# Performance work log

Hardware: AMD Instinct MI355X
Metric: run time of the kernel (lower is better)

## Reference

```python
"""Hybrid decoder layer (Hymba-style parallel head groups): stick-breaking attention heads and
HGRN2 gated linear recurrence heads share one combined input projection and one output
projection, followed by a SwiGLU FFN. Sixteen learned meta tokens are prepended (inside a
leading 128-position chunk padded in front) and dropped at the output.

Inputs:  x (BATCH, SEQ, D_MODEL) float32 plus parameters (see setup_inputs).
Output:  (BATCH, SEQ, D_MODEL).
"""
import jax, jax.numpy as jnp
from jax import lax
import numpy as np

D_MODEL = 1024
BATCH = 2
SEQ = 8192
DEPTH = 1

N_META = 16
BLOCK = 128
SB_HEADS = 8
SB_HEAD_DIM = 64
SB_WIDTH = SB_HEADS * SB_HEAD_DIM
HG_HEADS = 4
HG_EXPAND = 128
HG_HEAD_DIM = 128
HG_F_WIDTH = HG_HEADS * HG_EXPAND
HG_WIDTH = HG_HEADS * HG_HEAD_DIM
MIX_WIDTH = SB_WIDTH + HG_WIDTH
IN_WIDTH = 3 * SB_WIDTH + 2 * HG_F_WIDTH + 2 * HG_WIDTH
D_FF = -(-8 * D_MODEL // (3 * 256)) * 256
RMS_EPS = 1e-6


def rmsnorm(x, g):
    xf = x.astype(jnp.float32)
    y = xf * lax.rsqrt(jnp.mean(xf * xf, axis=-1, keepdims=True) + RMS_EPS)
    return (y * g.astype(jnp.float32)).astype(x.dtype)


def group_rmsnorm(o, g, n_heads):
    B, L, W = o.shape
    of = o.astype(jnp.float32).reshape(B, L, n_heads, W // n_heads)
    of = of * lax.rsqrt(jnp.mean(of * of, axis=-1, keepdims=True) + RMS_EPS)
    return of.reshape(B, L, W) * g.astype(jnp.float32)


def split_heads(a, n_heads):
    B, L, W = a.shape
    return a.reshape(B, L, n_heads, W // n_heads).transpose(0, 2, 1, 3)


def merge_heads(a):
    B, H, L, d = a.shape
    return a.transpose(0, 2, 1, 3).reshape(B, L, H * d)


def stick_breaking_attention(q, k, v, key_valid):
    """q,k,v: (B,H,L,d); key_valid: (L,) bool. Strictly causal stick-breaking weights
    A[t,s] = sigmoid(z_ts) * prod_{s<j<t} (1 - sigmoid(z_tj)), evaluated in log space,
    swept over 128-query blocks."""
    B, H, L, Dh = q.shape
    nb = L // BLOCK
    scale = Dh ** -0.5
    q_blocks = q.reshape(B, H, nb, BLOCK, Dh).transpose(2, 0, 1, 3, 4)
    key_pos = jnp.arange(L)

    def one_block(args):
        blk, qb = args
        q_pos = blk * BLOCK + jnp.arange(BLOCK)
        z = jnp.einsum('bhqd,bhkd->bhqk', qb, k).astype(jnp.float32) * scale
        visible = (key_pos[None, :] < q_pos[:, None]) & key_valid[None, :]
        log_beta = jax.nn.log_sigmoid(z)
        log_one_minus = jnp.where(visible, jax.nn.log_sigmoid(-z), 0.0)
        later = lax.cumsum(log_one_minus, axis=3, reverse=True) - log_one_minus
        w = jnp.where(visible, jnp.exp(log_beta + later), 0.0)
        return jnp.einsum('bhqk,bhkd->bhqd', w.astype(v.dtype), v)

    out = lax.map(one_block, (jnp.arange(nb), q_blocks))
    return out.transpose(1, 2, 0, 3, 4).reshape(B, H, L, Dh)


def hgrn2_chunkwise(q, k, v, log_f):
    """q,k,log_f: (B,H,L,Dk); v: (B,H,L,Dv). S_t = diag(f_t) S_{t-1} + k_t v_t^T,
    o_t = S_t^T q_t, computed chunk by chunk (chunk = BLOCK) with a carried state."""
    B, H, L, Dk = q.shape
    Dv = v.shape[-1]
    nc = L // BLOCK

    def to_chunks(a):
        return a.astype(jnp.float32).reshape(B, H, nc, BLOCK, a.shape[-1]).transpose(2, 0, 1, 3, 4)

    causal = jnp.tril(jnp.ones((BLOCK, BLOCK), dtype=bool))

    def step(S, inp):
        qc, kc, vc, gc = inp
        b = jnp.cumsum(gc, axis=2)
        diff = b[:, :, :, None, :] - b[:, :, None, :, :]
        decay = jnp.exp(jnp.where(causal[:, :, None], diff, -jnp.inf))
        scores = jnp.einsum('bhtsk,bhsk->bhts', qc[:, :, :, None, :] * decay, kc)
        o = (jnp.einsum('bhts,bhsv->bhtv', scores, vc)
             + jnp.einsum('bhtk,bhkv->bhtv', qc * jnp.exp(b), S))
        b_last = b[:, :, -1:, :]
        S = (S * jnp.exp(b_last[:, :, 0, :, None])
             + jnp.einsum('bhsk,bhsv->bhkv', kc * jnp.exp(b_last - b), vc))
        return S, o

    S0 = jnp.zeros((B, H, Dk, Dv), jnp.float32)
    _, o = lax.scan(step, S0, (to_chunks(q), to_chunks(k), to_chunks(v), to_chunks(log_f)))
    return o.transpose(1, 2, 0, 3, 4).reshape(B, H, L, Dv)


def hybrid_layer(h, key_valid, lower_bound, norm1_g, w_in, sb_norm_g, hg_norm_g, w_out,
                 norm2_g, w_gate, w_up, w_down):
    dt = h.dtype
    u = rmsnorm(h, norm1_g)
    proj = u @ w_in
    cuts = np.cumsum([SB_WIDTH, SB_WIDTH, SB_WIDTH, HG_F_WIDTH, HG_F_WIDTH, HG_WIDTH])
    sb_q, sb_k, sb_v, hg_q, hg_f, hg_i, hg_g = jnp.split(proj, cuts, axis=-1)

    o_sb = stick_breaking_attention(split_heads(sb_q, SB_HEADS), split_heads(sb_k, SB_HEADS),
                                    split_heads(sb_v, SB_HEADS), key_valid)
    o_sb = group_rmsnorm(merge_heads(o_sb), sb_norm_g, SB_HEADS)

    lb = lower_bound.astype(jnp.float32)
    log_f = jnp.logaddexp(jnp.log(lb), jnp.log1p(-lb) + jax.nn.log_sigmoid(hg_f.astype(jnp.float32)))
    hg_k = -jnp.expm1(log_f)
    valid = key_valid[None, :, None]
    log_f = jnp.where(valid, log_f, 0.0)
    hg_k = jnp.where(valid, hg_k, 0.0)
    o_hg = hgrn2_chunkwise(split_heads(hg_q, HG_HEADS), split_heads(hg_k, HG_HEADS),
                           split_heads(hg_i, HG_HEADS), split_heads(log_f, HG_HEADS))
    o_hg = group_rmsnorm(merge_heads(o_hg), hg_norm_g, HG_HEADS) * jax.nn.silu(hg_g.astype(jnp.float32))

    mix = jnp.concatenate([o_sb, o_hg], axis=-1).astype(dt) @ w_out
    h = h + mix

    u2 = rmsnorm(h, norm2_g)
    ffn = (jax.nn.silu(u2 @ w_gate) * (u2 @ w_up)) @ w_down
    return h + ffn


def setup_inputs(seed: int = 0) -> dict:
    key = jax.random.key(seed)
    ks = jax.random.split(key, 16)
    f32 = jnp.float32
    nrm = lambda k, shape, s: jax.random.normal(k, shape, f32) * s
    return {
        "x": nrm(ks[0], (BATCH, SEQ, D_MODEL), 1.0),
        "meta_tokens": nrm(ks[1], (N_META, D_MODEL), 1.0),
        "norm1_g": 1.0 + nrm(ks[2], (DEPTH, D_MODEL), 0.02),
        "w_in": nrm(ks[3], (DEPTH, D_MODEL, IN_WIDTH), D_MODEL ** -0.5),
        "sb_norm_g": 1.0 + nrm(ks[4], (DEPTH, SB_WIDTH), 0.02),
        "hg_norm_g": 1.0 + nrm(ks[5], (DEPTH, HG_WIDTH), 0.02),
        "hg_lb_logits": nrm(ks[6], (DEPTH + 1, HG_F_WIDTH), 0.5),
        "w_out": nrm(ks[7], (DEPTH, MIX_WIDTH, D_MODEL), MIX_WIDTH ** -0.5),
        "norm2_g": 1.0 + nrm(ks[8], (DEPTH, D_MODEL), 0.02),
        "w_gate": nrm(ks[9], (DEPTH, D_MODEL, D_FF), D_MODEL ** -0.5),
        "w_up": nrm(ks[10], (DEPTH, D_MODEL, D_FF), D_MODEL ** -0.5),
        "w_down": nrm(ks[11], (DEPTH, D_FF, D_MODEL), D_FF ** -0.5),
        "final_norm_g": 1.0 + nrm(ks[12], (D_MODEL,), 0.02),
    }


def reference(x, meta_tokens, norm1_g, w_in, sb_norm_g, hg_norm_g, hg_lb_logits, w_out,
              norm2_g, w_gate, w_up, w_down, final_norm_g):
    B = x.shape[0]
    pad = jnp.zeros((B, BLOCK - N_META, D_MODEL), x.dtype)
    meta = jnp.broadcast_to(meta_tokens.astype(x.dtype)[None], (B, N_META, D_MODEL))
    h = jnp.concatenate([pad, meta, x], axis=1)
    L = h.shape[1]
    key_valid = jnp.arange(L) >= (BLOCK - N_META)
    lower_bounds = jnp.cumsum(jax.nn.softmax(hg_lb_logits.astype(jnp.float32), axis=0), axis=0)
    for layer in range(DEPTH):
        h = hybrid_layer(h, key_valid, lower_bounds[layer], norm1_g[layer], w_in[layer],
                         sb_norm_g[layer], hg_norm_g[layer], w_out[layer], norm2_g[layer],
                         w_gate[layer], w_up[layer], w_down[layer])
    h = rmsnorm(h, final_norm_g)
    return h[:, BLOCK:, :]
```

## Files before the change

kernel.hip:

```cpp
#include <hip/hip_runtime.h>
#include <hip/hip_cooperative_groups.h>
#include <cstdio>
#include <cstdint>
namespace cg = cooperative_groups;
namespace pg8 {
#define PG8_LAS __attribute__((address_space(3)))
typedef unsigned short bf16_t;
typedef short bf16x8 __attribute__((ext_vector_type(8)));
typedef float f32x4 __attribute__((ext_vector_type(4)));
typedef unsigned u32x4 __attribute__((ext_vector_type(4)));
constexpr int BM = 256, BK = 64, HALF = 128, HTB = HALF * BK * 2  , STAGE_BYTES = 8 * HTB, NXCD = 8, WGM = 8;

__host__ __device__ __forceinline__ int lds_byte(int r, int c) { const int st = (r >> 4) * 2 + (c >> 5), rr = r & 15, cc = c & 31, ob = rr * 64 + cc * 2; return st * 1024 + (ob ^ (((ob >> 9) & 1) << 5)); }
__host__ __device__ __forceinline__ void stage_rc(int b, int& R, int& C) { const int st = b / 1024, sb = b % 1024, swz = sb ^ (((sb >> 9) & 1) << 5); R = (st >> 1) * 16 + swz / 64; C = (st & 1) * 32 + (swz % 64) / 2; }
__host__ __device__ __forceinline__ int perm32(int rho) { const int n = rho >> 4, i = rho & 15; return 8 * (i >> 2) + 4 * n + (i & 3); }

struct Unit { int pm, pn; };
struct Gemm { const bf16_t* A; const bf16_t* Bt; int M, N, K; };

struct StaticOrder {
    int nM, nN, nwg, G, c, rep;
    __host__ __device__ void init(int M, int N, int G_, int c_) { nM = M / BM; nN = N / BM; nwg = nM * nN; G = G_; c = c_; rep = 1; }
    __host__ __device__ bool next(int i, Unit& u) const {
        const long L = (long)i * G + c; if (L >= (long)nwg * rep) return false;
        int wgid = (int)(L % nwg); { const int q = nwg / NXCD, r = nwg % NXCD, xcd = wgid % NXCD, off = wgid / NXCD; wgid = (xcd < r ? xcd * (q + 1) : r * (q + 1) + (xcd - r) * q) + off; }
        const int nig = WGM * nN, gid = wgid / nig, fm = gid * WGM, gsz = (nM - fm) < WGM ? (nM - fm) : WGM;
        u.pm = fm + ((wgid % nig) % gsz); u.pn = (wgid % nig) / gsz; return true;
    }
    __device__ __forceinline__ void a_ready(const Unit&) const {}
    __device__ __forceinline__ void done(const Unit&) const {}
};

__device__ __forceinline__ unsigned cvt_pk_bf16(float lo, float hi) { unsigned r; asm volatile("v_cvt_pk_bf16_f32 %0, %1, %2" : "=v"(r) : "v"(lo), "v"(hi)); return r; }
typedef float f32x2 __attribute__((ext_vector_type(2)));
typedef float f32x2_t __attribute__((ext_vector_type(2))); typedef __bf16 bf16x2_t __attribute__((ext_vector_type(2)));
__device__ __forceinline__ unsigned cvtpk(float lo, float hi) { f32x2_t v = {lo, hi}; bf16x2_t b = __builtin_convertvector(v, bf16x2_t); return __builtin_bit_cast(unsigned, b); }
typedef unsigned u32x2 __attribute__((ext_vector_type(2)));

struct EpiProj {
    static constexpr bool PERM = true, AFTER_DRAIN = false;
    bf16_t* proj; float* logf; const float* lbl;
    __device__ __forceinline__ void operator()(const f32x4 (&acc)[2][2][4][2], const Unit& u, int wr, int wc, int fr, int fq) const {
        const int row0 = u.pm * BM + wr * 64 + fr, colt = u.pn * BM, seg = colt >> 9;
        if (seg != 4) {
            const float sc = (seg == 0) ? 0.125f : 1.f;
            const int pc = (colt < 2048 ? colt : colt - 512) + wc * 32 + 8 * fq;
#pragma unroll
            for (int ai = 0; ai < 2; ++ai)
#pragma unroll
                for (int m = 0; m < 4; ++m) { bf16_t* rowp = proj + (size_t)(row0 + ai * HALF + m * 16) * 3072 + pc;
#pragma unroll
                    for (int bj = 0; bj < 2; ++bj) { const f32x4 v0 = acc[ai][bj][m][0] * sc, v1 = acc[ai][bj][m][1] * sc;
                        u32x4 w; w.x = cvtpk(v0[0], v0[1]); w.y = cvtpk(v0[2], v0[3]); w.z = cvtpk(v1[0], v1[1]); w.w = cvtpk(v1[2], v1[3]);
                        *(u32x4*)(rowp + bj * HALF) = w; } }
        } else {
            const int c0 = colt - 2048 + wc * 32 + 8 * fq;
            float oml[2][8];
#pragma unroll
            for (int bj = 0; bj < 2; ++bj)
#pragma unroll
                for (int e = 0; e < 8; ++e) { const int c = c0 + bj * HALF + e; oml[bj][e] = 1.0f / (1.0f + __expf(lbl[c] - lbl[512 + c])); }
#pragma unroll
            for (int ai = 0; ai < 2; ++ai)
#pragma unroll
                for (int m = 0; m < 4; ++m) { const int row = row0 + ai * HALF + m * 16; const bool valid = (row % 8320) >= 112; float* rowp = logf + (size_t)row * 512 + c0;
#pragma unroll
                    for (int bj = 0; bj < 2; ++bj)
#pragma unroll
                        for (int n = 0; n < 2; ++n) { f32x4 o;
#pragma unroll
                            for (int e = 0; e < 4; ++e) { const float f = acc[ai][bj][m][n][e]; const float k = oml[bj][4 * n + e] * __builtin_amdgcn_rcpf(1.0f + __expf(f)); o[e] = valid ? __logf(1.0f - k) : 0.f; }
                            *(f32x4*)(rowp + bj * HALF + 4 * n) = o; } }
        }
    }
};

struct EpiResid {
    static constexpr bool PERM = false, AFTER_DRAIN = true;
    const float* base; float* out; bf16_t* outb; float* ss;
    __device__ __forceinline__ void fused(f32x4 (&acc)[2][2][4][2], const Unit& u, int wr, int wc, int fr, int fq, PG8_LAS unsigned char* lds, int wid, int lane) const {
        PG8_LAS float* P = (PG8_LAS float*)lds;
        const int col0 = u.pn * BM + wc * 32 + 4 * fq;
#pragma unroll
        for (int ai = 0; ai < 2; ++ai) {
            f32x4 pre[4][2][2];
#pragma unroll
            for (int m = 0; m < 4; ++m) { const size_t off = (size_t)(u.pm * BM + ai * HALF + wr * 64 + m * 16 + fr) * 1024 + col0;
#pragma unroll
                for (int bj = 0; bj < 2; ++bj)
#pragma unroll
                    for (int n = 0; n < 2; ++n) pre[m][bj][n] = *(const f32x4*)(base + off + bj * HALF + n * 16); }
            asm volatile("" ::: "memory");
#pragma unroll
            for (int m = 0; m < 4; ++m) { const int r = ai * HALF + wr * 64 + m * 16 + fr; const size_t off = (size_t)(u.pm * BM + r) * 1024 + col0; float s = 0.f;
#pragma unroll
                for (int bj = 0; bj < 2; ++bj)
#pragma unroll
                    for (int n = 0; n < 2; ++n) { const f32x4 o = pre[m][bj][n] + acc[ai][bj][m][n];
                        if (out) *(f32x4*)(out + off + bj * HALF + n * 16) = o;
                        s += (o[0] * o[0] + o[1] * o[1]) + (o[2] * o[2] + o[3] * o[3]);
                        if (outb) { u32x2 w; w.x = cvtpk(o[0], o[1]); w.y = cvtpk(o[2], o[3]); *(u32x2*)(outb + off + bj * HALF + n * 16) = w; } }
                s += __shfl_xor(s, 16); s += __shfl_xor(s, 32);
                if (fq == 0) P[r * 4 + wc] = s; }
            asm volatile("" ::: "memory");
        }
        __syncthreads();
        const int tid = wid * 64 + lane;
        if (tid < 256) { const float t = (P[tid * 4 + 0] + P[tid * 4 + 1]) + (P[tid * 4 + 2] + P[tid * 4 + 3]); ss[(size_t)(u.pm * BM + tid) * 4 + u.pn] = t; }
    }
};

struct EpiSwiglu {
    static constexpr bool PERM = true, AFTER_DRAIN = false;
    bf16_t* hid; const float* ss;
    __device__ __forceinline__ void operator()(const f32x4 (&acc)[2][2][4][2], const Unit& u, int wr, int wc, int fr, int fq) const {
        const int row0 = u.pm * BM + wr * 64 + fr, col0 = u.pn * HALF + wc * 32 + 8 * fq;
#pragma unroll
        for (int ai = 0; ai < 2; ++ai)
#pragma unroll
            for (int m = 0; m < 4; ++m) { const int row = row0 + ai * HALF + m * 16; const f32x4 s4 = *(const f32x4*)(ss + (size_t)row * 4);
                const float rstd = __builtin_amdgcn_rsqf(((s4[0] + s4[1]) + (s4[2] + s4[3])) * (1.0f / 1024.0f) + 1e-6f);
                float a[8];
#pragma unroll
                for (int n = 0; n < 2; ++n)
#pragma unroll
                    for (int e = 0; e < 4; ++e) { const float g = acc[ai][0][m][n][e] * rstd, up = acc[ai][1][m][n][e] * rstd; a[4 * n + e] = g * __builtin_amdgcn_rcpf(1.0f + __expf(-g)) * up; }
                u32x4 w; w.x = cvtpk(a[0], a[1]); w.y = cvtpk(a[2], a[3]); w.z = cvtpk(a[4], a[5]); w.w = cvtpk(a[6], a[7]);
                *(u32x4*)(hid + (size_t)row * 2816 + col0) = w; }
// ... 266 lines not shown
    const size_t rbase = (m0 + tq * 32) * 512 + h * 128 + k;
    const float* lfp = LOGF + rbase;
#pragma unroll
    for (int i = 0; i < 32; ++i) { const float lf = lfp[(size_t)i * 512]; run += lf; pre[i] = run; kk[i] = 1.0f - __expf(lf); }
    tot[tq * 128 + k] = run;
    const bf16_t* qp = PROJ + (m0 + tq * 32) * PW + 1536 + h * 128 + k;
    float qv[32];
#pragma unroll
    for (int i = 0; i < 32; ++i) qv[i] = __uint_as_float((unsigned)qp[(size_t)i * PW] << 16);
    __syncthreads();
    float off = 0.f, blast = 0.f;
#pragma unroll
    for (int q = 0; q < 4; ++q) { const float t = tot[q * 128 + k]; if (q < tq) off += t; blast += t; }
    const float e0 = pre[15], e1 = pre[31];
    const float c0 = __expf(blast - off - e0), c1 = __expf(blast - off - e1);
    bf16_t *khp = KH + rbase, *qtp = QT + rbase, *qbp = QB + rbase;
#pragma unroll
    for (int i = 0; i < 32; i += 2) {
        const float aE = i < 16 ? e0 : e1, aB = i < 16 ? 0.f : e0, cE = i < 16 ? c0 : c1;
        const float kh0 = kk[i] * __expf(aE - pre[i]), kh1 = kk[i + 1] * __expf(aE - pre[i + 1]);
        const unsigned khw = cvtpk(kh0, kh1), qtw = cvtpk(qv[i] * __expf(pre[i] - aB), qv[i + 1] * __expf(pre[i + 1] - aB)), qbw = cvtpk(qv[i] * __expf(pre[i] + off), qv[i + 1] * __expf(pre[i + 1] + off));
        khp[(size_t)i * 512] = (bf16_t)(khw & 0xffffu); khp[(size_t)(i + 1) * 512] = (bf16_t)(khw >> 16);
        qtp[(size_t)i * 512] = (bf16_t)(qtw & 0xffffu); qtp[(size_t)(i + 1) * 512] = (bf16_t)(qtw >> 16);
        qbp[(size_t)i * 512] = (bf16_t)(qbw & 0xffffu); qbp[(size_t)(i + 1) * 512] = (bf16_t)(qbw >> 16);
        *(unsigned*)(kT + k * 136 + tq * 32 + i) = cvtpk(kh0 * cE, kh1 * cE); }
    DB[(size_t)unit * 1024 + (2 * tq) * 128 + k] = __expf(e0); DB[(size_t)unit * 1024 + (2 * tq + 1) * 128 + k] = __expf(e1 - e0);
    if (tq == 0) DEC[unit * 128 + k] = __expf(blast);
    __syncthreads();
    if (light) return;
    const int r = lane & 15, quad = lane >> 4;
    f32x4 acc[8];
#pragma unroll
    for (int vt = 0; vt < 8; ++vt) acc[vt] = (f32x4){0.f, 0.f, 0.f, 0.f};
#pragma unroll
    for (int ss = 0; ss < 4; ++ss) { const bf16x8 a = *(const bf16x8*)(kT + (16 * w + r) * 136 + 32 * ss + quad * 8);
#pragma unroll
        for (int vt = 0; vt < 8; ++vt) { const bf16x8 bb = *(const bf16x8*)(vT + (16 * vt + r) * 136 + 32 * ss + quad * 8); acc[vt] = __builtin_amdgcn_mfma_f32_16x16x32_bf16(a, bb, acc[vt], 0, 0, 0); } }
#pragma unroll
    for (int vt = 0; vt < 8; ++vt) { u32x2 o; o.x = cvtpk(acc[vt][0], acc[vt][1]); o.y = cvtpk(acc[vt][2], acc[vt][3]);
        *(u32x2*)(UT + (size_t)unit * 16384 + (16 * vt + r) * 128 + 16 * w + quad * 4) = o; }
    __syncthreads();
}

__device__ __forceinline__ void attn_unit(int au, const bf16_t* PROJ, const float* sbn, bf16_t* MIX, bf16_t* vl) {
    const int lane = threadIdx.x & 63, r32 = lane & 31, hh = lane >> 5;
    const int qt = au & 255, head = (au >> 8) & 7, b = au >> 11;
    const int q0 = 128 + 32 * qt; const size_t mb = (size_t)b * LP;
    const bf16_t* Qp = PROJ + (mb + q0 + r32) * PW + head * 64 + 8 * hh;
    bf16x8 qf[4];
#pragma unroll
    for (int ds = 0; ds < 4; ++ds) qf[ds] = *(const bf16x8*)(Qp + 16 * ds);
    f32x16 o0, o1;
#pragma unroll
    for (int i = 0; i < 16; ++i) { o0[i] = 0.f; o1[i] = 0.f; }
    float carry = 0.f; const int qpos = q0 + r32;
    const int prow = lane >> 3, pcol = (lane & 7) * 8;
    const bf16_t* Kbase = PROJ + (mb + r32) * PW + 512 + head * 64 + 8 * hh;
    const bf16_t* Vbase = PROJ + (mb + prow) * PW + 1024 + head * 64 + pcol;
    int kt = q0 >> 5;
    bf16x8 kn[4]; u32x4 vn[4];
#pragma unroll
    for (int ds = 0; ds < 4; ++ds) kn[ds] = *(const bf16x8*)(Kbase + (size_t)(32 * kt) * PW + 16 * ds);
#pragma unroll
    for (int i = 0; i < 4; ++i) vn[i] = *(const u32x4*)(Vbase + (size_t)(32 * kt + 8 * i) * PW);
    for (;;) {
        const int kv0 = 32 * kt; const bool more = kt > 3;
        bf16x8 kf[4];
#pragma unroll
        for (int ds = 0; ds < 4; ++ds) kf[ds] = kn[ds];
#pragma unroll
        for (int i = 0; i < 4; ++i) *(u32x4*)(vl + (prow + 8 * i) * 72 + pcol) = vn[i];
        asm volatile("" ::: "memory");
        if (more) {
#pragma unroll
            for (int ds = 0; ds < 4; ++ds) kn[ds] = *(const bf16x8*)(Kbase + (size_t)(kv0 - 32) * PW + 16 * ds);
#pragma unroll
            for (int i = 0; i < 4; ++i) vn[i] = *(const u32x4*)(Vbase + (size_t)(kv0 - 32 + 8 * i) * PW);
        }
        f32x16 x;
#pragma unroll
        for (int i = 0; i < 16; ++i) x[i] = 0.f;
#pragma unroll
        for (int ds = 0; ds < 4; ++ds) x = __builtin_amdgcn_mfma_f32_32x32x16_bf16(kf[ds], qf[ds], x, 0, 0, 0);
        float lb[16], lom[16], gs[4] = {0.f, 0.f, 0.f, 0.f}; unsigned vmask = 0u;
#pragma unroll
        for (int i = 0; i < 16; ++i) { const int kv = kv0 + (i & 3) + 8 * (i >> 2) + 4 * hh; const bool vis = (kv < qpos) && (kv >= 112);
            const float z = x[i]; const float l = fminf(z, 0.f) - __logf(1.0f + __expf(-fabsf(z)));
            lb[i] = l; lom[i] = vis ? (l - z) : 0.f; gs[i >> 2] += lom[i]; vmask |= vis ? (1u << i) : 0u; }
        float ps[4], T[4]; float run = 0.f;
#pragma unroll
        for (int g = 0; g < 4; ++g) ps[g] = __shfl_xor(gs[g], 32);
#pragma unroll
        for (int g = 3; g >= 0; --g) { T[g] = run + (hh == 0 ? ps[g] : 0.f); run += gs[g] + ps[g]; }
        float wv[16];
#pragma unroll
        for (int g = 0; g < 4; ++g) { float a = carry + T[g];
#pragma unroll
            for (int e = 3; e >= 0; --e) { const int i = 4 * g + e; wv[i] = ((vmask >> i) & 1u) ? __expf(lb[i] + a) : 0.f; a += lom[i]; } }
        carry += run;
        bf16x8 xs[2];
#pragma unroll
        for (int s = 0; s < 2; ++s) { u32x4 pw; pw.x = cvtpk(wv[8 * s], wv[8 * s + 1]); pw.y = cvtpk(wv[8 * s + 2], wv[8 * s + 3]); pw.z = cvtpk(wv[8 * s + 4], wv[8 * s + 5]); pw.w = cvtpk(wv[8 * s + 6], wv[8 * s + 7]);
            xs[s] = __builtin_bit_cast(bf16x8, pw); }
        const bf16_t* vp = vl + (4 * hh) * 72 + r32;
#pragma unroll
        for (int s = 0; s < 2; ++s) {
            bf16x8 va, vb;
#pragma unroll
            for (int j = 0; j < 8; ++j) { const bf16_t* p = vp + (16 * s + 8 * (j >> 2) + (j & 3)) * 72; va[j] = (short)p[0]; vb[j] = (short)p[32]; }
            o0 = __builtin_amdgcn_mfma_f32_32x32x16_bf16(va, xs[s], o0, 0, 0, 0);
            o1 = __builtin_amdgcn_mfma_f32_32x32x16_bf16(vb, xs[s], o1, 0, 0, 0);
        }
        asm volatile("" ::: "memory");
        if (!more || __all(carry < -105.0f)) break;
        --kt;
    }
    float ss = 0.f;
#pragma unroll
    for (int i = 0; i < 16; ++i) ss += o0[i] * o0[i] + o1[i] * o1[i];
    ss += __shfl_xor(ss, 32);
    const float rstd = 1.0f / sqrtf(ss * (1.0f / 64.0f) + EPS);
    bf16_t* orow = MIX + ((size_t)b * SEQ + q0 - 128 + r32) * D + head * 64;
#pragma unroll
    for (int g = 0; g < 4; ++g) { const int d0 = 8 * g + 4 * hh;
        const f32x4 g0 = *(const f32x4*)(sbn + head * 64 + d0), g1 = *(const f32x4*)(sbn + head * 64 + 32 + d0);
        u32x2 w0, w1;
        w0.x = cvtpk(o0[4 * g] * rstd * g0[0], o0[4 * g + 1] * rstd * g0[1]); w0.y = cvtpk(o0[4 * g + 2] * rstd * g0[2], o0[4 * g + 3] * rstd * g0[3]);
        w1.x = cvtpk(o1[4 * g] * rstd * g1[0], o1[4 * g + 1] * rstd * g1[1]); w1.y = cvtpk(o1[4 * g + 2] * rstd * g1[2], o1[4 * g + 3] * rstd * g1[3]);
        *(u32x2*)(orow + d0) = w0; *(u32x2*)(orow + 32 + d0) = w1; }
}

__device__ __forceinline__ void hg_out_stage(int bh, int c, const bf16_t* PROJ, const bf16_t* UT, const float* DEC, unsigned char* lds) {
    const int tid = threadIdx.x; const int b = bh >> 2, h = bh & 3;
    const size_t m0 = (size_t)b * LP + (size_t)c * 128;
    stage_vT(PROJ, m0, h, (bf16_t*)lds);
    bf16_t* sT = (bf16_t*)(lds + 34816);
    const int kc8 = (tid & 15) * 8, v0 = tid >> 4;
    float acc[4][8], prod[8];
#pragma unroll
    for (int j = 0; j < 8; ++j) { prod[j] = 1.0f;
#pragma unroll
        for (int ii = 0; ii < 4; ++ii) acc[ii][j] = 0.f; }
    for (int cp = c - 1; cp >= 0; --cp) {
        const size_t un = (size_t)(bh * 65 + cp);
        u32x4 e[4];
#pragma unroll
        for (int ii = 0; ii < 4; ++ii) e[ii] = *(const u32x4*)(UT + un * 16384 + (v0 + 32 * ii) * 128 + kc8);
        const f32x4 d0 = *(const f32x4*)(DEC + un * 128 + kc8), d1 = *(const f32x4*)(DEC + un * 128 + kc8 + 4);
#pragma unroll
        for (int ii = 0; ii < 4; ++ii)
#pragma unroll
            for (int j = 0; j < 4; ++j) { acc[ii][2 * j] += prod[2 * j] * bflo(e[ii][j]); acc[ii][2 * j + 1] += prod[2 * j + 1] * bfhi(e[ii][j]); }
        float mx = 0.f;
#pragma unroll
        for (int j = 0; j < 4; ++j) { prod[j] *= d0[j]; prod[4 + j] *= d1[j]; mx = fmaxf(mx, fmaxf(prod[j], prod[4 + j])); }
        if (__all(mx == 0.0f)) break;
    }
#pragma unroll
    for (int ii = 0; ii < 4; ++ii) { u32x4 w; w.x = cvtpk(acc[ii][0], acc[ii][1]); w.y = cvtpk(acc[ii][2], acc[ii][3]); w.z = cvtpk(acc[ii][4], acc[ii][5]); w.w = cvtpk(acc[ii][6], acc[ii][7]);
        *(u32x4*)(sT + (v0 + 32 * ii) * 136 + kc8) = w; }
}
__device__ __forceinline__ void hg_out_wave(int bh, int c, int i, const bf16_t* KH, const bf16_t* QT, const bf16_t* QB, const float* DB, const bf16_t* PROJ, const float* hgn, bf16_t* MIX, const unsigned char* lds) {
    const int lane = threadIdx.x & 63, r = lane & 15, quad = lane >> 4;
    const int b = bh >> 2, h = bh & 3, unit = bh * 65 + c;
    const size_t m0 = (size_t)b * LP + (size_t)c * 128;
    const bf16_t* vT = (const bf16_t*)lds; const bf16_t* sT = (const bf16_t*)(lds + 34816);
    const size_t mt = m0 + 16 * i + r; const int kc = h * 128 + quad * 8;
    const bf16_t* KHl = KH + (m0 + r) * 512 + kc;
    const float* DBl = DB + (size_t)unit * 1024 + quad * 8;
    bf16x8 qtl[4], qbr[4]; float g[4][8]; u32x4 khn[4]; f32x4 dn[4][2];
#pragma unroll
    for (int ks = 0; ks < 4; ++ks) { qtl[ks] = *(const bf16x8*)(QT + mt * 512 + kc + 32 * ks); qbr[ks] = *(const bf16x8*)(QB + mt * 512 + kc + 32 * ks);
        khn[ks] = *(const u32x4*)(KHl + (size_t)(16 * i) * 512 + 32 * ks);
        const float* dp = DBl + i * 128 + 32 * ks; dn[ks][0] = *(const f32x4*)dp; dn[ks][1] = *(const f32x4*)(dp + 4); }
    f32x4 o[8];
#pragma unroll
    for (int vt = 0; vt < 8; ++vt) o[vt] = (f32x4){0.f, 0.f, 0.f, 0.f};
    f32x4 scA = (f32x4){0.f, 0.f, 0.f, 0.f}, scB = scA; int jA = i;
    for (int jb = i; jb >= 0; --jb) {
        const int mode = (jb == i) ? 0 : ((jb == i - 1) ? 1 : 2);
        u32x4 kh[4];
#pragma unroll
        for (int ks = 0; ks < 4; ++ks) { kh[ks] = khn[ks];
            if (mode == 0) {
#pragma unroll
                for (int j = 0; j < 4; ++j) { g[ks][j] = __builtin_amdgcn_rcpf(fmaxf(dn[ks][0][j], 1e-30f)); g[ks][4 + j] = __builtin_amdgcn_rcpf(fmaxf(dn[ks][1][j], 1e-30f)); } }
            else if (mode == 2) {
#pragma unroll
                for (int j = 0; j < 4; ++j) { g[ks][j] *= dn[ks][0][j]; g[ks][4 + j] *= dn[ks][1][j]; } } }
        if (jb > 0) {
#pragma unroll
            for (int ks = 0; ks < 4; ++ks) { khn[ks] = *(const u32x4*)(KHl + (size_t)(16 * (jb - 1)) * 512 + 32 * ks);
                const float* dp = DBl + jb * 128 + 32 * ks; dn[ks][0] = *(const f32x4*)dp; dn[ks][1] = *(const f32x4*)(dp + 4); } }
        f32x4 sc = (f32x4){0.f, 0.f, 0.f, 0.f};
#pragma unroll
        for (int ks = 0; ks < 4; ++ks) { u32x4 t = kh[ks];
            if (mode != 1) {
#pragma unroll
                for (int j = 0; j < 4; ++j) t[j] = cvtpk(bflo(kh[ks][j]) * g[ks][2 * j], bfhi(kh[ks][j]) * g[ks][2 * j + 1]); }
            sc = __builtin_amdgcn_mfma_f32_16x16x32_bf16(__builtin_bit_cast(bf16x8, t), qtl[ks], sc, 0, 0, 0); }
        if (mode == 0) {
#pragma unroll
            for (int jj = 0; jj < 4; ++jj) if (quad * 4 + jj > r) sc[jj] = 0.f;
#pragma unroll
            for (int ks = 0; ks < 4; ++ks)
#pragma unroll
                for (int j = 0; j < 8; ++j) g[ks][j] = 1.0f; }
        const bool second = ((i - jb) & 1) != 0;
        if (!second) { scA = sc; jA = jb; scB = (f32x4){0.f, 0.f, 0.f, 0.f}; } else scB = sc;
        if (second || jb == 0) {
            u32x4 pp; pp.x = cvtpk(scA[0], scA[1]); pp.y = cvtpk(scA[2], scA[3]); pp.z = cvtpk(scB[0], scB[1]); pp.w = cvtpk(scB[2], scB[3]);
            const bf16x8 pf = __builtin_bit_cast(bf16x8, pp);
            const int cA = 16 * jA + quad * 4, cB = 16 * jb + quad * 4;
#pragma unroll
            for (int vt = 0; vt < 8; ++vt) { const bf16_t* vp = vT + (16 * vt + r) * 136;
                const u32x2 a0 = *(const u32x2*)(vp + cA), a1 = *(const u32x2*)(vp + cB); u32x4 av; av.x = a0.x; av.y = a0.y; av.z = a1.x; av.w = a1.y;
                o[vt] = __builtin_amdgcn_mfma_f32_16x16x32_bf16(__builtin_bit_cast(bf16x8, av), pf, o[vt], 0, 0, 0); }
        }
    }
#pragma unroll
    for (int ks = 0; ks < 4; ++ks)
#pragma unroll
        for (int vt = 0; vt < 8; ++vt) { const bf16x8 sf = *(const bf16x8*)(sT + (16 * vt + r) * 136 + 32 * ks + quad * 8); o[vt] = __builtin_amdgcn_mfma_f32_16x16x32_bf16(sf, qbr[ks], o[vt], 0, 0, 0); }
    float ss = 0.f;
#pragma unroll
    for (int vt = 0; vt < 8; ++vt) ss += (o[vt][0] * o[vt][0] + o[vt][1] * o[vt][1]) + (o[vt][2] * o[vt][2] + o[vt][3] * o[vt][3]);
    ss += __shfl_xor(ss, 16); ss += __shfl_xor(ss, 32);
    const float rstd = __builtin_amdgcn_rsqf(ss * (1.0f / 128.0f) + EPS);
    const bf16_t* gp = PROJ + mt * PW + 2560 + h * 128 + quad * 4;
    bf16_t* op = MIX + ((size_t)b * SEQ + (size_t)c * 128 - 128 + 16 * i + r) * D + 512 + h * 128 + quad * 4;
#pragma unroll
    for (int vt = 0; vt < 8; ++vt) { const u32x2 gw = *(const u32x2*)(gp + 16 * vt); const f32x4 gn = *(const f32x4*)(hgn + h * 128 + 16 * vt + quad * 4);
        const float g0 = bflo(gw.x), g1 = bfhi(gw.x), g2 = bflo(gw.y), g3 = bfhi(gw.y);
        u32x2 ow; ow.x = cvtpk(o[vt][0] * rstd * gn[0] * (g0 * __builtin_amdgcn_rcpf(1.0f + __expf(-g0))), o[vt][1] * rstd * gn[1] * (g1 * __builtin_amdgcn_rcpf(1.0f + __expf(-g1))));
        ow.y = cvtpk(o[vt][2] * rstd * gn[2] * (g2 * __builtin_amdgcn_rcpf(1.0f + __expf(-g2))), o[vt][3] * rstd * gn[3] * (g3 * __builtin_amdgcn_rcpf(1.0f + __expf(-g3))));
        *(u32x2*)(op + 16 * vt) = ow; }
}

#define LAS __attribute__((address_space(3)))
#define XB_TMO      128
#define XB_XCNT(j)  (256  + 64 * (j))
#define XB_XSUB(j)  (1280 + 64 * (j))
#define XB_XGEN(j)  (2304 + 64 * (j))
// ... 65 lines not shown
#define REP_HL 1
#endif
#ifndef REP_AT
#define REP_AT 1
#endif
#ifndef REP_P2C
#define REP_P2C 1
#endif
#ifndef REP_SYNC
#define REP_SYNC 1
#endif
#ifndef REP_P0
#define REP_P0 1
#endif
#ifndef REP_P3
#define REP_P3 1
#endif
#ifndef REP_P5
#define REP_P5 1
#endif
#ifndef REP_P2B
#define REP_P2B 1
#endif
#ifndef REP_P1
#define REP_P1 1
#endif
#ifndef REP_P4
#define REP_P4 1
#endif
#define GSYNC() do { for (int rs_ = 0; rs_ < REP_SYNC; ++rs_) xcd_barrier(xbar); } while (0)
struct Args { const float* in[13]; float* out; unsigned char* ws; long long pad; };
__global__ void __launch_bounds__(512, 2) hybrid_fwd(Args a) {
    extern __shared__ __attribute__((aligned(16))) unsigned char lds[];
    cg::grid_group grid = cg::this_grid();
    const int tid = threadIdx.x, lane = tid & 63, wave = __builtin_amdgcn_readfirstlane(tid >> 6);
    const int G = gridDim.x, bx = blockIdx.x;
    typedef const __attribute__((address_space(4))) unsigned char* kptr_t;
    kptr_t kp = (kptr_t)__builtin_amdgcn_kernarg_segment_ptr();
#define KIN(i) (*(const float* const __attribute__((address_space(4)))*)(kp + 8 * (i)))
#define PH_BEGIN() asm volatile("" : "+s"(kp)); unsigned char* const ws = *(unsigned char* const __attribute__((address_space(4)))*)(kp + 112)
#define W_BF(off) ((bf16_t*)(ws + (off)))
#define W_F32(off) ((float*)(ws + (off)))
    volatile LAS unsigned* bst = (volatile LAS unsigned*)((LAS unsigned char*)lds + LDS_BYTES - 64);
    if (tid == 0) { bst[0] = 0u; bst[1] = 0u; }
    __syncthreads();
    const XcdBarrier xbar = xcd_barrier_post((unsigned*)a.ws, bst);
    PG8_LAS unsigned char* ldsp = (PG8_LAS unsigned char*)lds;

    {
        PH_BEGIN(); const float *x = KIN(0), *meta = KIN(1), *n1g = KIN(2), *w_in = KIN(3), *w_out = KIN(7), *n2g = KIN(8), *w_gate = KIN(9), *w_up = KIN(10), *w_down = KIN(11);
        bf16_t *Win_t = W_BF(WS_WIN), *Wout_t = W_BF(WS_WOUT), *Wgu_t = W_BF(WS_WGU), *Wdn_t = W_BF(WS_WDN), *U = W_BF(WS_U);
        float* scr = (float*)(lds + wave * 16384);
        const int gw = bx * 8 + wave, NGW = G * 8;
        constexpr int I_IN = (D / 64) * (INW / 32), I_OUT = (D / 64) * (D / 32), I_G = (D / 64) * (FF / 32), I_DN = (FF / 64) * (D / 32);
        constexpr int NITEMS = I_IN + I_OUT + 2 * I_G + I_DN;
        for (int it = gw; it < NITEMS * REP_P0; it += NGW) {
            int r = it % NITEMS;
            if (r < I_IN) { p0_transpose_item<0>(w_in, D, INW, Win_t, nullptr, scr, r, lane); continue; } r -= I_IN;
            if (r < I_OUT) { p0_transpose_item<0>(w_out, D, D, Wout_t, nullptr, scr, r, lane); continue; } r -= I_OUT;
            if (r < I_G) { p0_transpose_item<1>(w_gate, D, FF, Wgu_t, n2g, scr, r, lane); continue; } r -= I_G;
            if (r < I_G) { p0_transpose_item<2>(w_up, D, FF, Wgu_t, n2g, scr, r, lane); continue; } r -= I_G;
            p0_transpose_item<0>(w_down, FF, D, Wdn_t, nullptr, scr, r, lane);
        }
        for (int mm = gw * 4; mm < MP * REP_P0; mm += NGW * 4) u_rows4(mm % MP, x, meta, n1g, U, lane);
    }
    if (a.pad != 0) grid.sync();
    GSYNC();
    {
        PH_BEGIN(); const float* lbl = KIN(6); bf16_t *U = W_BF(WS_U), *Win_t = W_BF(WS_WIN), *PROJ = W_BF(WS_PROJ); float* LOGF = W_F32(WS_LOGF);
        pg8::Gemm g{U, Win_t, MP, INW, D}; pg8::StaticOrder S; S.init(MP, INW, G, bx); S.rep = REP_P1;
        pg8::EpiProj E{PROJ, LOGF, lbl};
        pg8::gemm_phase<pg8::EpiProj, pg8::StaticOrder, true, true>(ldsp, g, S, E);
    }
    GSYNC();
    {
        PH_BEGIN(); const float* sbn = KIN(4); bf16_t *PROJ = W_BF(WS_PROJ), *UT = W_BF(WS_UT), *MIX = W_BF(WS_MIX); float *LOGF = W_F32(WS_LOGF), *DB = W_F32(WS_U), *DEC = W_F32(WS_SMALL);
        bf16_t* KH = *(bf16_t* const __attribute__((address_space(4)))*)(kp + 104); bf16_t *QT = KH + (size_t)MP * 512, *QB = KH + (size_t)MP * 1024;
        for (int uu = bx; uu < 512 * REP_HL; uu += G) hg_local_unit(((uu >> 6) & 7) * 65 + (uu & 63), false, LOGF, PROJ, KH, QT, QB, DB, UT, DEC, lds);
        for (int uu = bx; uu < 8; uu += G) hg_local_unit(uu * 65 + 64, true, LOGF, PROJ, KH, QT, QB, DB, UT, DEC, lds);
        for (int au = bx * 8 + wave; au < 4096 * REP_AT; au += G * 8) attn_unit(au & 4095, PROJ, sbn, MIX, (bf16_t*)(lds + 73728 + wave * 4608));
    }
    GSYNC();
    {
        PH_BEGIN(); const float* hgn = KIN(5); const float* DEC = W_F32(WS_SMALL); bf16_t *PROJ = W_BF(WS_PROJ), *UT = W_BF(WS_UT), *MIX = W_BF(WS_MIX); const float* DB = W_F32(WS_U);
        const bf16_t* KH = *(bf16_t* const __attribute__((address_space(4)))*)(kp + 104); const bf16_t *QT = KH + (size_t)MP * 512, *QB = KH + (size_t)MP * 1024;
        for (int rr = 0; rr < REP_P2C; ++rr) {
            const int bhA = bx >> 6, bhB = 4 + (bx >> 6), cc = (bx & 63) + 1;
            hg_out_stage(bhA, cc, PROJ, UT, DEC, lds); hg_out_stage(bhB, cc, PROJ, UT, DEC, lds + 69632);
            __syncthreads();
            hg_out_wave(bhA, cc, wave, KH, QT, QB, DB, PROJ, hgn, MIX, lds);
            hg_out_wave(bhB, cc, 7 - wave, KH, QT, QB, DB, PROJ, hgn, MIX, lds + 69632);
            __syncthreads();
        }
    }
    GSYNC();
    {
        PH_BEGIN(); const float* x = KIN(0); float* out = *(float* const __attribute__((address_space(4)))*)(kp + 104); bf16_t *MIX = W_BF(WS_MIX), *Wout_t = W_BF(WS_WOUT), *H2B = W_BF(WS_LOGF); float* SS2 = W_F32(WS_SMALL + 512 * 1024);
        pg8::Gemm g{MIX, Wout_t, MX, D, D}; pg8::StaticOrder S; S.init(MX, D, G, bx); S.rep = REP_P3;
        pg8::EpiResid E{x, nullptr, H2B, SS2};
        pg8::gemm_phase<pg8::EpiResid, pg8::StaticOrder, false, true>(ldsp, g, S, E);
    }
    GSYNC();
    {
        PH_BEGIN(); bf16_t *H2B = W_BF(WS_LOGF), *Wgu_t = W_BF(WS_WGU), *HID = W_BF(WS_PROJ); float* SS2 = W_F32(WS_SMALL + 512 * 1024);
        pg8::Gemm g{H2B, Wgu_t, MX, 2 * FF, D}; pg8::StaticOrder S; S.init(MX, 2 * FF, G, bx); S.rep = REP_P4;
        pg8::EpiSwiglu E{HID, SS2};
        pg8::gemm_phase<pg8::EpiSwiglu, pg8::StaticOrder, true, true>(ldsp, g, S, E);
    }
    GSYNC();
    {
        PH_BEGIN(); const float* fng = KIN(12); float* out = *(float* const __attribute__((address_space(4)))*)(kp + 104); bf16_t *HID = W_BF(WS_PROJ), *Wdn_t = W_BF(WS_WDN); float* SS3 = W_F32(WS_SMALL + 768 * 1024);
        pg8::Gemm g{HID, Wdn_t, MX, D, FF}; pg8::StaticOrder S; S.init(MX, D, G, bx); S.rep = REP_P5;
        pg8::EpiFinal E{W_BF(WS_LOGF), out, SS3, (unsigned*)(ws + 16384), fng};
        pg8::gemm_phase<pg8::EpiFinal, pg8::StaticOrder, false, true>(ldsp, g, S, E);
    }
}

extern "C" void kernel_launch(void* const* d_in, const int* in_sizes, int n_in, void* d_out, int out_size, void* d_ws, size_t ws_size, hipStream_t stream) {
    static int ready = 0;
    if (!ready) {
        if (n_in != 13 || out_size != MX * D || ws_size < 242 * MiB) { fprintf(stderr, "kernel_launch: unexpected problem shape (n_in %d, out %d, ws %zu)\n", n_in, out_size, ws_size); ready = -1; return; }
        if (hipFuncSetAttribute((const void*)hybrid_fwd, hipFuncAttributeMaxDynamicSharedMemorySize, LDS_BYTES) != hipSuccess) { fprintf(stderr, "kernel_launch: hipFuncSetAttribute failed\n"); ready = -1; return; }
        ready = 1;
    }
    if (ready < 0) return;
    Args a{};
    for (int i = 0; i < 13; ++i) a.in[i] = (const float*)d_in[i];
    a.out = (float*)d_out; a.ws = (unsigned char*)d_ws; a.pad = 0;
    if (hipMemsetAsync(d_ws, 0, 32768, stream) != hipSuccess) { fprintf(stderr, "kernel_launch: memset failed\n"); return; }
    void* args[] = {&a};
    const hipError_t e = hipLaunchCooperativeKernel((const void*)hybrid_fwd, dim3(NWG), dim3(512), args, LDS_BYTES, stream);
    if (e != hipSuccess) fprintf(stderr, "kernel_launch: cooperative launch failed: %s\n", hipGetErrorString(e));
}
```

Baseline: 630.0 us.

## Move stick-breaking weights to linear space and precompute HGRN chunk prefix states

The stick-breaking attention inner loop now works in base-2 linear space. The Q scale folds in log2(e), sigmoid and one-minus-sigmoid come from exp2 and rcp, and the per-element masking only runs on edge tiles. The running product is carried as a log2 value, and the early-exit threshold is adjusted to match. Separately, the HGRN2 inter-chunk state, which each output block used to recompute with an O(c) backward sweep, now comes from a new grid phase with a sequential scan that writes every chunk's prefix state. The output stage then just copies that state into LDS. This trades an extra grid sync and more workspace traffic for removing quadratic redundant work and reducing transcendental cost.

```diff
diff --git a/kernel.hip b/kernel.hip
--- a/kernel.hip
+++ b/kernel.hip
@@ -43,7 +43,7 @@
     __device__ __forceinline__ void operator()(const f32x4 (&acc)[2][2][4][2], const Unit& u, int wr, int wc, int fr, int fq) const {
         const int row0 = u.pm * BM + wr * 64 + fr, colt = u.pn * BM, seg = colt >> 9;
         if (seg != 4) {
-            const float sc = (seg == 0) ? 0.125f : 1.f;
+            const float sc = (seg == 0) ? 0.18033688011112042f : 1.f;
             const int pc = (colt < 2048 ? colt : colt - 512) + wc * 32 + 8 * fq;
 #pragma unroll
             for (int ai = 0; ai < 2; ++ai)
@@ -476,22 +476,28 @@
         for (int i = 0; i < 16; ++i) x[i] = 0.f;
 #pragma unroll
         for (int ds = 0; ds < 4; ++ds) x = __builtin_amdgcn_mfma_f32_32x32x16_bf16(kf[ds], qf[ds], x, 0, 0, 0);
-        float lb[16], lom[16], gs[4] = {0.f, 0.f, 0.f, 0.f}; unsigned vmask = 0u;
-#pragma unroll
-        for (int i = 0; i < 16; ++i) { const int kv = kv0 + (i & 3) + 8 * (i >> 2) + 4 * hh; const bool vis = (kv < qpos) && (kv >= 112);
-            const float z = x[i]; const float l = fminf(z, 0.f) - __logf(1.0f + __expf(-fabsf(z)));
-            lb[i] = l; lom[i] = vis ? (l - z) : 0.f; gs[i >> 2] += lom[i]; vmask |= vis ? (1u << i) : 0u; }
-        float ps[4], T[4]; float run = 0.f;
-#pragma unroll
-        for (int g = 0; g < 4; ++g) ps[g] = __shfl_xor(gs[g], 32);
-#pragma unroll
-        for (int g = 3; g >= 0; --g) { T[g] = run + (hh == 0 ? ps[g] : 0.f); run += gs[g] + ps[g]; }
+        float be[16], om[16];
+        const bool edge = (kt == (q0 >> 5)) || (kt == 3);
+#pragma unroll
+        for (int i = 0; i < 16; ++i) { const float zp = x[i]; const float u = __builtin_amdgcn_exp2f(-fabsf(zp)); const float s = __builtin_amdgcn_rcpf(1.0f + u), us = u * s;
+            be[i] = zp > 0.f ? s : us; om[i] = zp > 0.f ? us : s; }
+        if (edge) {
+#pragma unroll
+            for (int i = 0; i < 16; ++i) { const int kv = kv0 + (i & 3) + 8 * (i >> 2) + 4 * hh; const bool vis = (kv < qpos) && (kv >= 112); be[i] = vis ? be[i] : 0.f; om[i] = vis ? om[i] : 1.0f; } }
+        float gp[4], pp[4], T[4]; float run = 1.0f;
+#pragma unroll
+        for (int g = 0; g < 4; ++g) gp[g] = (om[4 * g] * om[4 * g + 1]) * (om[4 * g + 2] * om[4 * g + 3]);
+#pragma unroll
+        for (int g = 0; g < 4; ++g) pp[g] = __shfl_xor(gp[g], 32);
+#pragma unroll
+        for (int g = 3; g >= 0; --g) { T[g] = hh == 0 ? run * pp[g] : run; run *= gp[g] * pp[g]; }
+        const float C = __builtin_amdgcn_exp2f(carry);
         float wv[16];
 #pragma unroll
-        for (int g = 0; g < 4; ++g) { float a = carry + T[g];
-#pragma unroll
-            for (int e = 3; e >= 0; --e) { const int i = 4 * g + e; wv[i] = ((vmask >> i) & 1u) ? __expf(lb[i] + a) : 0.f; a += lom[i]; } }
-        carry += run;
+        for (int g = 0; g < 4; ++g) { float a = C * T[g];
+#pragma unroll
+            for (int e = 3; e >= 0; --e) { const int i = 4 * g + e; wv[i] = be[i] * a; a *= om[i]; } }
+        carry += __builtin_amdgcn_logf(run);
         bf16x8 xs[2];
 #pragma unroll
         for (int s = 0; s < 2; ++s) { u32x4 pw; pw.x = cvtpk(wv[8 * s], wv[8 * s + 1]); pw.y = cvtpk(wv[8 * s + 2], wv[8 * s + 3]); pw.z = cvtpk(wv[8 * s + 4], wv[8 * s + 5]); pw.w = cvtpk(wv[8 * s + 6], wv[8 * s + 7]);
@@ -506,7 +512,7 @@
             o1 = __builtin_amdgcn_mfma_f32_32x32x16_bf16(vb, xs[s], o1, 0, 0, 0);
         }
         asm volatile("" ::: "memory");
-        if (!more || __all(carry < -105.0f)) break;
+        if (!more || __all(carry < -152.0f)) break;
         --kt;
     }
     float ss = 0.f;
@@ -524,35 +530,14 @@
         *(u32x2*)(orow + d0) = w0; *(u32x2*)(orow + 32 + d0) = w1; }
 }
 
-__device__ __forceinline__ void hg_out_stage(int bh, int c, const bf16_t* PROJ, const bf16_t* UT, const float* DEC, unsigned char* lds) {
-    const int tid = threadIdx.x; const int b = bh >> 2, h = bh & 3;
+__device__ __forceinline__ void hg_out_stage(int bh, int c, const bf16_t* PROJ, const bf16_t* UT, unsigned char* lds) {
+    const int tid = threadIdx.x; const int b = bh >> 2, h = bh & 3, unit = bh * 65 + c;
     const size_t m0 = (size_t)b * LP + (size_t)c * 128;
     stage_vT(PROJ, m0, h, (bf16_t*)lds);
     bf16_t* sT = (bf16_t*)(lds + 34816);
-    const int kc8 = (tid & 15) * 8, v0 = tid >> 4;
-    float acc[4][8], prod[8];
-#pragma unroll
-    for (int j = 0; j < 8; ++j) { prod[j] = 1.0f;
-#pragma unroll
-        for (int ii = 0; ii < 4; ++ii) acc[ii][j] = 0.f; }
-    for (int cp = c - 1; cp >= 0; --cp) {
-        const size_t un = (size_t)(bh * 65 + cp);
-        u32x4 e[4];
-#pragma unroll
-        for (int ii = 0; ii < 4; ++ii) e[ii] = *(const u32x4*)(UT + un * 16384 + (v0 + 32 * ii) * 128 + kc8);
-        const f32x4 d0 = *(const f32x4*)(DEC + un * 128 + kc8), d1 = *(const f32x4*)(DEC + un * 128 + kc8 + 4);
-#pragma unroll
-        for (int ii = 0; ii < 4; ++ii)
-#pragma unroll
-            for (int j = 0; j < 4; ++j) { acc[ii][2 * j] += prod[2 * j] * bflo(e[ii][j]); acc[ii][2 * j + 1] += prod[2 * j + 1] * bfhi(e[ii][j]); }
-        float mx = 0.f;
-#pragma unroll
-        for (int j = 0; j < 4; ++j) { prod[j] *= d0[j]; prod[4 + j] *= d1[j]; mx = fmaxf(mx, fmaxf(prod[j], prod[4 + j])); }
-        if (__all(mx == 0.0f)) break;
-    }
-#pragma unroll
-    for (int ii = 0; ii < 4; ++ii) { u32x4 w; w.x = cvtpk(acc[ii][0], acc[ii][1]); w.y = cvtpk(acc[ii][2], acc[ii][3]); w.z = cvtpk(acc[ii][4], acc[ii][5]); w.w = cvtpk(acc[ii][6], acc[ii][7]);
-        *(u32x4*)(sT + (v0 + 32 * ii) * 136 + kc8) = w; }
+#pragma unroll
+    for (int ii = 0; ii < 4; ++ii) { const int p = tid + 512 * ii, s = p >> 4, vc = p & 15;
+        const u32x4 e = *(const u32x4*)(UT + (size_t)unit * 16384 + s * 128 + vc * 8); *(u32x4*)(sT + s * 136 + vc * 8) = e; }
 }
 __device__ __forceinline__ void hg_out_wave(int bh, int c, int i, const bf16_t* KH, const bf16_t* QT, const bf16_t* QB, const float* DB, const bf16_t* PROJ, const float* hgn, bf16_t* MIX, const unsigned char* lds) {
     const int lane = threadIdx.x & 63, r = lane & 15, quad = lane >> 4;
@@ -784,11 +769,31 @@
     }
     GSYNC();
     {
-        PH_BEGIN(); const float* hgn = KIN(5); const float* DEC = W_F32(WS_SMALL); bf16_t *PROJ = W_BF(WS_PROJ), *UT = W_BF(WS_UT), *MIX = W_BF(WS_MIX); const float* DB = W_F32(WS_U);
+        PH_BEGIN(); const bf16_t* __restrict__ UT = W_BF(WS_UT); bf16_t* __restrict__ SP = W_BF(WS_SPREV); const float* __restrict__ DEC = W_F32(WS_SMALL);
+        for (int rb = 0; rb < REP_P2B; ++rb) {
+        const int gid = bx * 512 + tid;
+        if (gid < 65536) { const int bh = gid >> 13, e2 = gid & 8191, k2 = (2 * e2) & 127;
+            float s0 = 0.f, s1 = 0.f;
+            for (int c0 = 0; c0 < 64; c0 += 32) {
+                unsigned uu[32]; float d0[32], d1[32];
+#pragma unroll
+                for (int j = 0; j < 32; ++j) { const int unit = bh * 65 + c0 + j; uu[j] = *((const unsigned*)(UT + (size_t)unit * 16384) + e2);
+                    const float2 dd = *(const float2*)(DEC + unit * 128 + k2); d0[j] = dd.x; d1[j] = dd.y; }
+#pragma unroll
+                for (int j = 0; j < 32; ++j) { const int unit = bh * 65 + c0 + j; *((unsigned*)(SP + (size_t)unit * 16384) + e2) = cvtpk(s0, s1);
+                    s0 = d0[j] * s0 + bflo(uu[j]); s1 = d1[j] * s1 + bfhi(uu[j]); }
+            }
+            *((unsigned*)(SP + (size_t)(bh * 65 + 64) * 16384) + e2) = cvtpk(s0, s1);
+        }
+        }
+    }
+    GSYNC();
+    {
+        PH_BEGIN(); const float* hgn = KIN(5); bf16_t *PROJ = W_BF(WS_PROJ), *UT = W_BF(WS_SPREV), *MIX = W_BF(WS_MIX); const float* DB = W_F32(WS_U);
         const bf16_t* KH = *(bf16_t* const __attribute__((address_space(4)))*)(kp + 104); const bf16_t *QT = KH + (size_t)MP * 512, *QB = KH + (size_t)MP * 1024;
         for (int rr = 0; rr < REP_P2C; ++rr) {
             const int bhA = bx >> 6, bhB = 4 + (bx >> 6), cc = (bx & 63) + 1;
-            hg_out_stage(bhA, cc, PROJ, UT, DEC, lds); hg_out_stage(bhB, cc, PROJ, UT, DEC, lds + 69632);
+            hg_out_stage(bhA, cc, PROJ, UT, lds); hg_out_stage(bhB, cc, PROJ, UT, lds + 69632);
             __syncthreads();
             hg_out_wave(bhA, cc, wave, KH, QT, QB, DB, PROJ, hgn, MIX, lds);
             hg_out_wave(bhB, cc, 7 - wave, KH, QT, QB, DB, PROJ, hgn, MIX, lds + 69632);
```

After: 616.7 us. 1.02x faster.
